# Optimization experiments

Measured on AMD Instinct MI355X. Metric: run time of the kernel, lower is better.

Reference implementation:

```python
import math
import numpy as np
import jax
import jax.numpy as jnp
from jax import lax

D_MODEL = 1024
BATCH = 4
SEQ = 8192
DEPTH = 2

GRID_W = 64
CTX_LEN = 256
N_EVEN = (DEPTH + 1) // 2
N_ODD = DEPTH // 2
N_MOD = 9
DN_ALPHA = float((2 * DEPTH) ** 0.25)
DN_BETA = float((8 * DEPTH) ** -0.25)
LN_EPS = 1e-6
RMS_EPS = 1e-6
SUBLN_EPS = 1e-5
ROPE_BASE = 10000.0
Q_BLOCK = 128
NEG_INF = -1e30

D_FF = 2816

A_HEADS = 8
A_NOPE = 64
A_ROPE = 32
A_V = 64
A_Q_RANK = 256
A_KV_RANK = 128
A_SCALE = float((A_NOPE + A_ROPE) ** -0.5)
A_WIDTH = A_HEADS * A_V

B_HEADS = 4
B_HD = 64
B_SCALE = float(B_HD ** -0.5)
B_QK = B_HEADS * 2 * B_HD
B_WIDTH = B_HEADS * 2 * B_HD

C_GROUPS = 4
C_WINDOWS = (2, 4, 8, 16)
C_GW = 128
C_WIDTH = C_GROUPS * C_GW

D_HEADS = 8
D_HD = 64
D_SCALE = float(D_HD ** -0.5)
D_WIDTH = D_HEADS * D_HD
NA_ROWS = 8
NA_COLS = 16

EV_Q_COLS = A_Q_RANK + B_QK
EV_KV_COLS = A_KV_RANK + A_ROPE + B_QK + B_QK
EV_COLS = EV_Q_COLS + EV_KV_COLS
EV_MIX = A_WIDTH + B_WIDTH
OD_Q_COLS = C_WIDTH + D_WIDTH
OD_COLS = OD_Q_COLS + 2 * D_WIDTH
OD_MIX = C_WIDTH + D_WIDTH


def layer_norm(x, g, b):
    xf = x.astype(jnp.float32)
    mu = jnp.mean(xf, -1, keepdims=True)
    var = jnp.mean(jnp.square(xf - mu), -1, keepdims=True)
    y = (xf - mu) * lax.rsqrt(var + LN_EPS)
    return (y * g.astype(jnp.float32) + b.astype(jnp.float32)).astype(x.dtype)


def rms_norm(x, g, eps=RMS_EPS):
    xf = x.astype(jnp.float32)
    y = xf * lax.rsqrt(jnp.mean(jnp.square(xf), -1, keepdims=True) + eps)
    return (y * g.astype(jnp.float32)).astype(x.dtype)


def modulate(x, shift, scale):
    return x * (1 + scale) + shift


def post_norm(x, y, g, b):
    return layer_norm(DN_ALPHA * x + y, g, b)


def swiglu(h, w_gate, w_up, w_down):
    return (jax.nn.silu(h @ w_gate) * (h @ w_up)) @ w_down


def axial_rope_tables(n, rot_dim):
    t = jnp.arange(n, dtype=jnp.int32)
    row = (t // GRID_W).astype(jnp.float32)
    col = (t % GRID_W).astype(jnp.float32)
    quarter = rot_dim // 4
    inv = ROPE_BASE ** (-jnp.arange(quarter, dtype=jnp.float32) / quarter)
    ang_r = row[:, None] * inv[None, :]
    ang_c = col[:, None] * inv[None, :]
    ang = jnp.concatenate([ang_r, ang_r, ang_c, ang_c], -1)
    return jnp.cos(ang), jnp.sin(ang)


def maybe_rope(x, tables):
    if tables is None:
        return x
    cos, sin = tables
    if x.ndim == 4:
        cos, sin = cos[:, None, :], sin[:, None, :]
    xf = x.astype(jnp.float32)
    x1, x2, x3, x4 = jnp.split(xf, 4, axis=-1)
    rot = jnp.concatenate([-x2, x1, -x4, x3], -1)
    return (xf * cos + rot * sin).astype(x.dtype)


def softmax_f32(s, scale):
    return jax.nn.softmax(s.astype(jnp.float32) * scale, axis=-1)


def softmax_attend(q, k, v, scale):
    p = softmax_f32(jnp.einsum('bqhd,bkhd->bhqk', q, k), scale)
    return jnp.einsum('bhqk,bkhd->bqhd', p.astype(v.dtype), v)


def mla_attend(q_nope, q_pe, k_nope, k_pe, v):
    s = jnp.einsum('bqhd,bkhd->bhqk', q_nope, k_nope) + jnp.einsum('bqhr,bkr->bhqk', q_pe, k_pe)
    p = softmax_f32(s, A_SCALE)
    return jnp.einsum('bhqk,bkhd->bqhd', p.astype(v.dtype), v)


def diff_attend(q1, q2, k1, k2, v, lam, lam_init, g_sub):
    p1 = softmax_f32(jnp.einsum('bqhd,bkhd->bhqk', q1, k1), B_SCALE)
    p2 = softmax_f32(jnp.einsum('bqhd,bkhd->bhqk', q2, k2), B_SCALE)
    o = jnp.einsum('bhqk,bkhd->bqhd', (p1 - lam * p2).astype(v.dtype), v)
    return rms_norm(o, g_sub, SUBLN_EPS) * (1.0 - lam_init)


def sweep_query_blocks(fn, *qs):
    b, n = qs[0].shape[:2]
    nb = n // Q_BLOCK
    blocks = tuple(jnp.moveaxis(q.reshape((b, nb, Q_BLOCK) + q.shape[2:]), 1, 0) for q in qs)
    out = lax.map(lambda blk: fn(*blk), blocks)
    out = jnp.moveaxis(out, 0, 1)
    return out.reshape((b, n) + out.shape[3:])


def even_queries(qp, g_qlat, w_uq, rope_a, rope_b):
    b, n, _ = qp.shape
    q = (rms_norm(qp[..., :A_Q_RANK], g_qlat) @ w_uq).reshape(b, n, A_HEADS, A_NOPE + A_ROPE)
    bq = qp[..., A_Q_RANK:].reshape(b, n, B_HEADS, 2, B_HD)
    return (q[..., :A_NOPE], maybe_rope(q[..., A_NOPE:], rope_a),
            maybe_rope(bq[..., 0, :], rope_b), maybe_rope(bq[..., 1, :], rope_b))


def even_keys(kp, g_kvlat, w_ukv, rope_a, rope_b):
    b, n, _ = kp.shape
    kv = (rms_norm(kp[..., :A_KV_RANK], g_kvlat) @ w_ukv).reshape(b, n, A_HEADS, A_NOPE + A_V)
    k_pe = maybe_rope(kp[..., A_KV_RANK:A_KV_RANK + A_ROPE], rope_a)
    o = A_KV_RANK + A_ROPE
    bk = kp[..., o:o + B_QK].reshape(b, n, B_HEADS, 2, B_HD)
    v_b = kp[..., o + B_QK:].reshape(b, n, B_HEADS, 2 * B_HD)
    return (kv[..., :A_NOPE], k_pe, kv[..., A_NOPE:],
            maybe_rope(bk[..., 0, :], rope_b), maybe_rope(bk[..., 1, :], rope_b), v_b)


def even_mixer(h, hc, w_in, w_out, g_qlat, g_kvlat, w_uq, w_ukv, lam_vec, g_sub, lam_init, ctx_out):
    b, n, _ = h.shape
    m = hc.shape[1]
    rope_a = axial_rope_tables(n, A_ROPE)
    rope_b = axial_rope_tables(n, B_HD)
    lv = lam_vec.astype(jnp.float32)
    lam = jnp.exp(jnp.sum(lv[0] * lv[1])) - jnp.exp(jnp.sum(lv[2] * lv[3])) + lam_init
    p = h @ w_in
    pc = hc @ (w_in if ctx_out else w_in[:, EV_Q_COLS:])
    keys_ctx = even_keys(pc[..., -EV_KV_COLS:], g_kvlat, w_ukv, None, None)
    keys_lat = even_keys(p[..., EV_Q_COLS:], g_kvlat, w_ukv, rope_a, rope_b)
    kn, kpe, va, k1, k2, vb = [jnp.concatenate([kl, kc], axis=1) for kl, kc in zip(keys_lat, keys_ctx)]

    def block(qn, qpe, q1, q2):
        bq = qn.shape[1]
        oa = mla_attend(qn, qpe, kn, kpe, va).reshape(b, bq, A_WIDTH)
        ob = diff_attend(q1, q2, k1, k2, vb, lam, lam_init, g_sub).reshape(b, bq, B_WIDTH)
        return jnp.concatenate([oa, ob], -1)

    y = sweep_query_blocks(block, *even_queries(p[..., :EV_Q_COLS], g_qlat, w_uq, rope_a, rope_b)) @ w_out
    if not ctx_out:
        return y, None
    kn_c, kpe_c, va_c, k1_c, k2_c, vb_c = keys_ctx
    qn_c, qpe_c, q1_c, q2_c = even_queries(pc[..., :EV_Q_COLS], g_qlat, w_uq, None, None)
    oa_c = mla_attend(qn_c, qpe_c, kn_c, kpe_c, va_c).reshape(b, m, A_WIDTH)
    ob_c = diff_attend(q1_c, q2_c, k1_c, k2_c, vb_c, lam, lam_init, g_sub).reshape(b, m, B_WIDTH)
    yc = jnp.concatenate([oa_c, ob_c], -1) @ w_out
    return y, yc


def window_mean(u, w):
    n = u.shape[1]
    left = w // 2
    right = w - 1 - left
    t = np.arange(n)
    lo = np.clip(t - left, 0, n)
    hi = np.clip(t + right + 1, 0, n)
    uf = u.astype(jnp.float32)
    csum = jnp.concatenate([jnp.zeros_like(uf[:, :1]), jnp.cumsum(uf, axis=1)], axis=1)
    cnt = jnp.asarray(hi - lo, jnp.float32)
    return ((csum[:, hi] - csum[:, lo]) / cnt[None, :, None]).astype(u.dtype)


def multiscale_pool(u, w_pool, pool_scale):
    b, n, _ = u.shape
    ug = u.reshape(b, n, C_GROUPS, C_GW)
    pooled = jnp.stack([window_mean(ug[:, :, g], w) for g, w in enumerate(C_WINDOWS)], axis=2) - ug
    return jnp.einsum('bngc,gcd->bngd', pooled, w_pool).reshape(b, n, C_WIDTH) * pool_scale


def neighbourhood_attend(q, k, v, k_ctx, v_ctx, rpb):
    b, n, h, d = q.shape
    rows = n // GRID_W
    wr = min(NA_ROWS, rows)
    rs = np.clip(np.arange(rows) - wr // 2, 0, rows - wr)
    j = np.arange(GRID_W)
    cs = np.clip(j - NA_COLS // 2, 0, GRID_W - NA_COLS)
    col_valid = (j[None, :] >= cs[:, None]) & (j[None, :] < cs[:, None] + NA_COLS)
    col_idx = np.clip(j[None, :] - j[:, None] + NA_COLS - 1, 0, 2 * NA_COLS - 2)
    q_rows = jnp.moveaxis(q.reshape(b, rows, GRID_W, h, d), 1, 0)
    k_grid = k.reshape(b, rows, GRID_W, h, d)
    v_grid = v.reshape(b, rows, GRID_W, h, d)
    nk = wr * GRID_W

    def row_fn(args):
        q_r, r, r0 = args
        k_blk = lax.dynamic_slice_in_dim(k_grid, r0, wr, axis=1).reshape(b, nk, h, d)
        v_blk = lax.dynamic_slice_in_dim(v_grid, r0, wr, axis=1).reshape(b, nk, h, d)
        row_off = r0 + jnp.arange(wr, dtype=jnp.int32) - r + NA_ROWS - 1
        bias = rpb[:, row_off[:, None, None], col_idx[None]].astype(jnp.float32)
        bias = jnp.where(col_valid[None, None], bias, NEG_INF)
        bias = bias.transpose(0, 2, 1, 3).reshape(h, GRID_W, nk)
        s_nb = jnp.einsum('bqhd,bkhd->bhqk', q_r, k_blk).astype(jnp.float32) * D_SCALE + bias
        s_cx = jnp.einsum('bqhd,bkhd->bhqk', q_r, k_ctx).astype(jnp.float32) * D_SCALE
        p = jax.nn.softmax(jnp.concatenate([s_nb, s_cx], -1), axis=-1).astype(v.dtype)
        return (jnp.einsum('bhqk,bkhd->bqhd', p[..., :nk], v_blk)
                + jnp.einsum('bhqk,bkhd->bqhd', p[..., nk:], v_ctx))

    out = lax.map(row_fn, (q_rows, jnp.arange(rows, dtype=jnp.int32), jnp.asarray(rs, jnp.int32)))
    return jnp.moveaxis(out, 0, 1).reshape(b, n, h, d)


def odd_mixer(h, hc, w_in, w_out, w_pool, pool_scale, rpb, ctx_out):
    b, n, _ = h.shape
    m = hc.shape[1]
    p = h @ w_in
    pc = hc @ (w_in if ctx_out else w_in[:, OD_Q_COLS:])
    q = p[..., C_WIDTH:OD_Q_COLS].reshape(b, n, D_HEADS, D_HD)
    k = p[..., OD_Q_COLS:OD_Q_COLS + D_WIDTH].reshape(b, n, D_HEADS, D_HD)
    v = p[..., OD_Q_COLS + D_WIDTH:].reshape(b, n, D_HEADS, D_HD)
    k_c = pc[..., -2 * D_WIDTH:-D_WIDTH].reshape(b, m, D_HEADS, D_HD)
    v_c = pc[..., -D_WIDTH:].reshape(b, m, D_HEADS, D_HD)
    y_pool = multiscale_pool(p[..., :C_WIDTH], w_pool, pool_scale)
    y_na = neighbourhood_attend(q, k, v, k_c, v_c, rpb).reshape(b, n, D_WIDTH)
    y = jnp.concatenate([y_pool, y_na], -1) @ w_out
# ... rest of the reference not shown
```

## Files before the change

### kernel.hip

```cpp
#include <hip/hip_runtime.h>
#include <hip/hip_cooperative_groups.h>
#include <cstdio>
#include <cstdint>
namespace cg = cooperative_groups;

#ifndef COOP
#define COOP 1
#endif

#define DI __device__ __forceinline__
typedef unsigned short bf16_t;
typedef short bf16x8 __attribute__((ext_vector_type(8)));
typedef short s16x4 __attribute__((ext_vector_type(4)));
typedef __bf16 bfx4 __attribute__((ext_vector_type(4)));
typedef __bf16 bfx2 __attribute__((ext_vector_type(2)));
typedef float f32x2 __attribute__((ext_vector_type(2)));
typedef float f32x4 __attribute__((ext_vector_type(4)));
typedef float f32x16 __attribute__((ext_vector_type(16)));
typedef unsigned u32x2 __attribute__((ext_vector_type(2)));
typedef unsigned u32x4 __attribute__((ext_vector_type(4)));
#define LDS_AS __attribute__((address_space(3)))

constexpr int DM = 1024, NB = 4, SEQ = 8192, CTX = 256, DFF = 2816;
constexpr int RL = NB * SEQ, RC = NB * CTX, RT = RL + RC;
constexpr int NK = SEQ + CTX;
constexpr float ALPHA = 1.41421356237f;
constexpr float LOG2E = 1.4426950408889634f;
constexpr float QA_SCALE = 0.10206207261596575f * LOG2E;
constexpr float QB_SCALE = 0.125f * LOG2E;
constexpr float QD_SCALE = 0.125f * LOG2E;
constexpr int NTHR = 512, NWAVE = NTHR / 64;

constexpr size_t SZ_WGU = 1024ull * 5632 * 2, SZ_WD = 2816ull * 1024 * 2;
constexpr size_t OFF_WGU = 0;
constexpr size_t OFF_WD = OFF_WGU + 4 * SZ_WGU;
constexpr size_t OFF_EVIN = OFF_WD + 4 * SZ_WD;
constexpr size_t OFF_EVOUT = OFF_EVIN + 1024ull * 2048 * 2;
constexpr size_t OFF_UQ = OFF_EVOUT + 1024ull * 1024 * 2;
constexpr size_t OFF_UKV = OFF_UQ + 256ull * 768 * 2;
constexpr size_t OFF_ODIN = OFF_UKV + 128ull * 1024 * 2;
constexpr size_t OFF_ODOUT = OFF_ODIN + 1024ull * 2048 * 2;
constexpr size_t OFF_POOL = OFF_ODOUT + 1024ull * 1024 * 2;
constexpr size_t OFF_MOD = OFF_POOL + 512ull * 512 * 2;
constexpr size_t OFF_TAR = OFF_MOD + 2ull * 5 * 9216 * 4;
constexpr size_t OFF_TAC = OFF_TAR + 128 * 8 * 8;
constexpr size_t OFF_TBR = OFF_TAC + 64 * 8 * 8;
constexpr size_t OFF_TBC = OFF_TBR + 128 * 16 * 8;
constexpr size_t OFF_LAM = OFF_TBC + 64 * 16 * 8;
constexpr size_t OFF_BAR = OFF_LAM + 256;
constexpr size_t OFF_X = OFF_BAR + 256;
constexpr size_t OFF_XM = OFF_X + (size_t)RT * 1024 * 4;
constexpr size_t OFF_HID = OFF_XM + (size_t)RT * 1024 * 2;
constexpr size_t WS_NEED = OFF_HID + (size_t)RT * DFF * 2;
constexpr size_t SZ_H96 = (size_t)NB * 8 * NK * 96 * 2, SZ_H64 = (size_t)NB * 8 * NK * 64 * 2;
constexpr size_t HOFF_QA = 0, HOFF_KA = SZ_H96, HOFF_VA = 2 * SZ_H96, HOFF_QB = HOFF_VA + SZ_H64, HOFF_QN = HOFF_QB + SZ_H64;
static_assert(HOFF_QN + (size_t)RT * 256 * 2 <= (size_t)RT * DFF * 2, "HID region overflow");
constexpr size_t HOFF_U = 0, HOFF_PL = SZ_H64, HOFF_QD = 2 * SZ_H64, HOFF_KD = 3 * SZ_H64, HOFF_VD = 4 * SZ_H64;
constexpr size_t OOFF_KB = 0, OOFF_VB = SZ_H64, OOFF_KVN = 2 * SZ_H64;
static_assert(OOFF_KVN + (size_t)RT * 128 * 2 <= (size_t)RL * 1024 * 4, "d_out region overflow");

struct Params {
    const float* in[24];
    float* out;
    char* ws;
};

DI int ltid() { int t = threadIdx.x; asm volatile("" : "+v"(t)); return t; }
DI int lbid() { int t = blockIdx.x; asm volatile("" : "+s"(t)); return t; }
DI unsigned pk2(float a, float b) { f32x2 v = {a, b}; bfx2 r = __builtin_convertvector(v, bfx2); return __builtin_bit_cast(unsigned, r); }
DI float bf2f(unsigned short u) { return __uint_as_float(((unsigned)u) << 16); }
DI float bflo(unsigned u) { return __uint_as_float(u << 16); }
DI float bfhi(unsigned u) { return __uint_as_float(u & 0xffff0000u); }
DI float silu_f(float x) { return x * __builtin_amdgcn_rcpf(1.f + __expf(-x)); }
DI f32x16 mfma32(bf16x8 a, bf16x8 b, f32x16 c) { return __builtin_amdgcn_mfma_f32_32x32x16_bf16(a, b, c, 0, 0, 0); }
DI s16x4 tr_read(const char* p) { bfx4 r = __builtin_amdgcn_ds_read_tr16_b64_v4bf16((LDS_AS bfx4*)p); return __builtin_bit_cast(s16x4, r); }
DI bf16x8 cat8(s16x4 lo, s16x4 hi) { return __builtin_shufflevector(lo, hi, 0, 1, 2, 3, 4, 5, 6, 7); }

struct RowInfo { int b, j, s; bool lat; };
DI RowInfo rowinfo(int row) {
    RowInfo r;
    if (row < RL) { r.b = row >> 13; r.j = row & 8191; r.s = r.b; r.lat = true; }
    else { int rc = row - RL; r.b = rc >> 8; r.j = 8192 + (rc & 255); r.s = 4; r.lat = false; }
    return r;
}
DI void store16(bf16_t* dst32, const f32x16& v, float sc, int hh) {
#pragma unroll
    for (int q4 = 0; q4 < 4; ++q4) {
        u32x2 w; w.x = pk2(v[4 * q4] * sc, v[4 * q4 + 1] * sc); w.y = pk2(v[4 * q4 + 2] * sc, v[4 * q4 + 3] * sc);
        *(u32x2*)(dst32 + 8 * q4 + 4 * hh) = w;
    }
}
DI f32x16 ropeB(const f32x16& v, const f32x2* tab, int hh) {
    f32x16 o;
#pragma unroll
    for (int r = 0; r < 8; ++r) {
        const int i = (r & 3) + 8 * (r >> 2) + 4 * hh;
        const f32x2 cs = tab[i];
        o[r] = v[r] * cs.x - v[r + 8] * cs.y;
        o[r + 8] = v[r + 8] * cs.x + v[r] * cs.y;
    }
    return o;
}
DI f32x16 ropeA(const f32x16& v, const f32x2* tr, const f32x2* tc, int hh) {
    f32x16 o;
#pragma unroll
    for (int r = 0; r < 4; ++r) {
        const int i = 4 * hh + r;
        const f32x2 a = tr[i], c = tc[i];
        o[r] = v[r] * a.x - v[r + 4] * a.y;
        o[r + 4] = v[r + 4] * a.x + v[r] * a.y;
        o[8 + r] = v[8 + r] * c.x - v[12 + r] * c.y;
        o[12 + r] = v[12 + r] * c.x + v[8 + r] * c.y;
    }
    return o;
}

constexpr int GA_S = 144, GB_S = 576;
constexpr int GSTAGE = 256 * GA_S + 64 * GB_S;
constexpr int GEMM_LDS = 2 * GSTAGE;

template <int BM, class Epi>
DI void gemm_tile(const bf16_t* __restrict__ A, int lda, const bf16_t* __restrict__ B, int ldb, int K, int row0, int col0, const Epi& epi, char* smem) {
    constexpr int MI = BM / 64, NA_ = BM / 64;
    const int tid = ltid(), lane = tid & 63, wave = tid >> 6, wm = wave >> 2, wn = wave & 3;
    const int l31 = lane & 31, hh = lane >> 5, q = (lane & 15) >> 2, p = lane & 3, nblk = (lane >> 4) & 1;
    f32x16 acc[MI][2];
#pragma unroll
    for (int i = 0; i < MI; ++i)
// ... 15 lines not shown
    __syncthreads();
#pragma unroll
    for (int i = 0; i < NA_; ++i) *(u32x4*)(smem + aw + 64 * i * GA_S) = ra[i];
#pragma unroll
    for (int i = 0; i < 4; ++i) *(u32x4*)(smem + bw + 16 * i * GB_S) = rb[i];
    if (nk > 1) {
#pragma unroll
        for (int i = 0; i < NA_; ++i) ra[i] = *(const u32x4*)(ag + 64 + (size_t)(64 * i) * lda);
#pragma unroll
        for (int i = 0; i < 4; ++i) rb[i] = *(const u32x4*)(bg + (size_t)(64 + 16 * i) * ldb);
    }
    __syncthreads();
    for (int kt = 0; kt < nk; ++kt) {
        const char* cur = smem + (kt & 1) * GSTAGE;
        char* nxt = smem + ((kt & 1) ^ 1) * GSTAGE;
        const bool w1 = kt + 1 < nk, l2 = kt + 2 < nk;
        const bf16_t* a2 = ag + (size_t)(kt + 2) * 64; const bf16_t* b2 = bg + (size_t)(kt + 2) * 64 * ldb;
#pragma unroll
        for (int s = 0; s < 4; ++s) {
            bf16x8 xf[MI], wf[2];
#pragma unroll
            for (int mi = 0; mi < MI; ++mi) xf[mi] = *(const bf16x8*)(cur + xoff + mi * 32 * GA_S + s * 32);
#pragma unroll
            for (int ni = 0; ni < 2; ++ni) {
                const char* wp = cur + woff + s * 16 * GB_S + ni * 64;
                wf[ni] = cat8(tr_read(wp), tr_read(wp + 4 * GB_S));
            }
#pragma unroll
            for (int mi = 0; mi < MI; ++mi)
#pragma unroll
                for (int ni = 0; ni < 2; ++ni) acc[mi][ni] = mfma32(wf[ni], xf[mi], acc[mi][ni]);
            if (w1) {
                if (s < NA_) *(u32x4*)(nxt + aw + 64 * s * GA_S) = ra[s];
                *(u32x4*)(nxt + bw + 16 * s * GB_S) = rb[s];
            }
            if (l2) {
                if (s < NA_) ra[s] = *(const u32x4*)(a2 + (size_t)(64 * s) * lda);
                rb[s] = *(const u32x4*)(b2 + (size_t)(16 * s) * ldb);
            }
            __builtin_amdgcn_sched_barrier(0);
        }
        __syncthreads();
    }
#pragma unroll
    for (int mi = 0; mi < MI; ++mi) epi(acc[mi][0], acc[mi][1], row0 + wm * (BM / 2) + mi * 32 + l31, col0 + wn * 64, hh);
}

template <class Epi>
DI void gemm_phase(const bf16_t* A, int lda, const bf16_t* B, int ldb, int N, int K, const Epi& epi, char* smem) {
    const int nt = N >> 8, small = (RC / 128) * nt;
    const int bid = lbid(), G = gridDim.x;
    if ((G & 7) == 0) {
        const int xcd = bid & 7, loc = bid >> 3, per = G >> 3, mine = (RL / 256 / 8) * nt;
        for (int i = loc; i < mine; i += per) gemm_tile<256>(A, lda, B, ldb, K, ((i & 15) * 8 + xcd) * 256, (i >> 4) * 256, epi, smem);
    } else {
        const int big = (RL / 256) * nt;
        for (int t = bid; t < big; t += G) gemm_tile<256>(A, lda, B, ldb, K, (t / nt) * 256, (t % nt) * 256, epi, smem);
    }
    for (int u = bid; u < small; u += G) gemm_tile<128>(A, lda, B, ldb, K, RL + (u / nt) * 128, (u % nt) * 256, epi, smem);
}

struct EpiSwiglu {
    bf16_t* hid;
    DI void operator()(const f32x16& a0, const f32x16& a1, int row, int cbase, int hh) const {
        bf16_t* dst = hid + (size_t)row * DFF + (cbase >> 1) + 4 * hh;
#pragma unroll
        for (int q4 = 0; q4 < 4; ++q4) {
            float h[4];
#pragma unroll
            for (int j = 0; j < 4; ++j) h[j] = silu_f(a0[4 * q4 + j]) * a1[4 * q4 + j];
            u32x2 w; w.x = pk2(h[0], h[1]); w.y = pk2(h[2], h[3]);
            *(u32x2*)(dst + 8 * q4) = w;
        }
    }
};
struct EpiResid {
    const float* res_lat; const float* res_ctx; float* X; const float* gate; float coef;
    DI void operator()(const f32x16& a0, const f32x16& a1, int row, int cbase, int hh) const {
        const int s = row < RL ? (row >> 13) : 4;
        const float* rp = row < RL ? res_lat + (size_t)row * 1024 : res_ctx + (size_t)(row - RL) * 1024;
        const float* gp = gate + s * 9216;
        float* xp = X + (size_t)row * 1024;
#pragma unroll
        for (int ni = 0; ni < 2; ++ni)
#pragma unroll
            for (int q4 = 0; q4 < 4; ++q4) {
                const int c = cbase + ni * 32 + 8 * q4 + 4 * hh;
                const f32x4 r = *(const f32x4*)(rp + c), g = *(const f32x4*)(gp + c);
                f32x4 z;
#pragma unroll
                for (int j = 0; j < 4; ++j) z[j] = ALPHA * r[j] + coef * g[j] * (ni ? a1[4 * q4 + j] : a0[4 * q4 + j]);
                *(f32x4*)(xp + c) = z;
            }
    }
};
struct EpiEvIn {
    bf16_t *QN, *QB, *KVN, *KA, *KB, *VB; const f32x2 *tAr, *tAc, *tBr, *tBc;
    DI void operator()(const f32x16& a0, const f32x16& a1, int row, int cbase, int hh) const {
        const RowInfo ri = rowinfo(row);
        const int gr = (ri.j >> 6) & 127, gc = ri.j & 63;
#pragma unroll
        for (int ni = 0; ni < 2; ++ni) {
            const int g = (cbase >> 5) + ni;
            const f32x16& v = ni ? a1 : a0;
            if (g < 8) store16(QN + (size_t)row * 256 + g * 32, v, 1.f, hh);
            else if (g < 24) {
                const int hv = (g - 8) >> 1, half = (g - 8) & 1;
// ... 27 lines not shown
            store16(QA + ((size_t)(ri.b * 8 + h) * NK + ri.j) * 96 + part * 32, w, QA_SCALE, hh);
        }
    }
};
struct EpiUKV {
    bf16_t *KA, *VA;
    DI void operator()(const f32x16& a0, const f32x16& a1, int row, int cbase, int hh) const {
        const RowInfo ri = rowinfo(row);
#pragma unroll
        for (int ni = 0; ni < 2; ++ni) {
            const int g = (cbase >> 5) + ni, h = g >> 2, part = g & 3;
            const size_t tk = (size_t)(ri.b * 8 + h) * NK + ri.j;
            if (part < 2) store16(KA + tk * 96 + part * 32, ni ? a1 : a0, 1.f, hh);
            else store16(VA + tk * 64 + (part - 2) * 32, ni ? a1 : a0, 1.f, hh);
        }
    }
};
struct EpiOdIn {
    bf16_t *U, *QD, *KD, *VD;
    DI void operator()(const f32x16& a0, const f32x16& a1, int row, int cbase, int hh) const {
        const RowInfo ri = rowinfo(row);
#pragma unroll
        for (int ni = 0; ni < 2; ++ni) {
            const int g = (cbase >> 5) + ni;
            const f32x16& v = ni ? a1 : a0;
            if (g < 16) store16(U + (size_t)row * 512 + g * 32, v, 1.f, hh);
            else {
                const int gg = (g - 16) & 15, h = gg >> 1, half = gg & 1;
                const size_t off = ((size_t)(ri.b * 8 + h) * NK + ri.j) * 64 + half * 32;
                if (g < 32) store16(QD + off, v, QD_SCALE, hh);
                else if (g < 48) store16(KD + off, v, 1.f, hh);
                else store16(VD + off, v, 1.f, hh);
            }
        }
    }
};
struct EpiPool {
    bf16_t* CC; const float* pscale; int gidx;
    DI void operator()(const f32x16& a0, const f32x16& a1, int row, int cbase, int hh) const {
#pragma unroll
        for (int ni = 0; ni < 2; ++ni)
#pragma unroll
            for (int q4 = 0; q4 < 4; ++q4) {
                const int c = gidx * 128 + cbase + ni * 32 + 8 * q4 + 4 * hh;
                const f32x4 s = *(const f32x4*)(pscale + c);
                const f32x16& v = ni ? a1 : a0;
                u32x2 w; w.x = pk2(v[4 * q4] * s[0], v[4 * q4 + 1] * s[1]); w.y = pk2(v[4 * q4 + 2] * s[2], v[4 * q4 + 3] * s[3]);
                *(u32x2*)(CC + (size_t)row * 1024 + c) = w;
            }
    }
};

constexpr int ATT_LDS = 64 * (96 + 8) * 2 + 64 * (128 * 2 + 64);
constexpr int RPB_OFF = ATT_LDS;
constexpr int SMEM_BYTES = GEMM_LDS;

struct NAInfo { int qr; int kstart; };

template <int DQK, int DV, bool NA>
DI void attend(const bf16_t* __restrict__ Q, int q0, const bf16_t* __restrict__ Kb, const bf16_t* __restrict__ Vb,
               int s0, int n0, int s1, int n1, f32x16 (&o)[DV / 32], char* smem, NAInfo na) {
    constexpr int KS = (DQK + 8) * 2, VS = DV * 2 + 64;
    constexpr int KCH = DQK / 8, KN = (64 * KCH + NTHR - 1) / NTHR, VCH = DV / 8, VN = (64 * VCH + NTHR - 1) / NTHR;
    constexpr int NS = DQK / 16, NDT = DV / 32;
    const int tid = ltid(), lane = tid & 63, wave = tid >> 6;
    const int l31 = lane & 31, hh = lane >> 5, q = (lane & 15) >> 2, p = lane & 3, dblk = (lane >> 4) & 1;
    char* sK = smem; char* sV = smem + 64 * KS;
    bf16x8 qf[NS];
    {
        const bf16_t* qp = Q + (size_t)(q0 + wave * 32 + l31) * DQK + hh * 8;
#pragma unroll
        for (int s = 0; s < NS; ++s) qf[s] = *(const bf16x8*)(qp + s * 16);
    }
#pragma unroll
    for (int d = 0; d < NDT; ++d)
#pragma unroll
        for (int r = 0; r < 16; ++r) o[d][r] = 0.f;
    float m = -INFINITY, l = 0.f;
    u32x4 rk[KN], rv[VN];
    const int nt = n0 + n1;
    auto gload = [&](int t) {
        const int j0 = t < n0 ? s0 + t * 64 : s1 + (t - n0) * 64;
#pragma unroll
        for (int i = 0; i < KN; ++i) { const int id = tid + NTHR * i, row = id / KCH, ch = id - row * KCH; if (id < 64 * KCH) rk[i] = *(const u32x4*)(Kb + (size_t)(j0 + row) * DQK + ch * 8); }
#pragma unroll
        for (int i = 0; i < VN; ++i) { const int id = tid + NTHR * i, row = id / VCH, ch = id - row * VCH; if (id < 64 * VCH) rv[i] = *(const u32x4*)(Vb + (size_t)(j0 + row) * DV + ch * 8); }
    };
    gload(0);
    int qc = 0, cs = 0, rs = 0;
    if (NA) { qc = (wave & 1) * 32 + l31; cs = min(max(qc - 8, 0), 48); rs = min(max(na.qr - 4, 0), 120); }
    const float* rpb = (const float*)(smem + RPB_OFF);
    for (int t = 0; t < nt; ++t) {
        __syncthreads();
#pragma unroll
        for (int i = 0; i < KN; ++i) { const int id = tid + NTHR * i, row = id / KCH, ch = id - row * KCH; if (id < 64 * KCH) *(u32x4*)(sK + row * KS + ch * 16) = rk[i]; }
#pragma unroll
        for (int i = 0; i < VN; ++i) { const int id = tid + NTHR * i, row = id / VCH, ch = id - row * VCH; if (id < 64 * VCH) *(u32x4*)(sV + row * VS + ch * 16) = rv[i]; }
        __syncthreads();
        if (t + 1 < nt) gload(t + 1);
        __builtin_amdgcn_sched_barrier(0);
        bool active = true; int kr = 0;
        if (NA && t < n0) { kr = na.kstart + t; active = (kr >= rs) && (kr < rs + 8); }
        if (active) {
#pragma unroll 1
            for (int sub = 0; sub < 2; ++sub) {
                f32x16 st;
#pragma unroll
                for (int r = 0; r < 16; ++r) st[r] = 0.f;
#pragma unroll
                for (int s = 0; s < NS; ++s) {
                    const bf16x8 kf = *(const bf16x8*)(sK + (sub * 32 + l31) * KS + (s * 16 + hh * 8) * 2);
                    st = mfma32(kf, qf[s], st);
                }
                if (NA && t < n0) {
                    const float* brow = rpb + (kr - na.qr + 7) * 31 + 15 - qc;
#pragma unroll
                    for (int r = 0; r < 16; ++r) {
                        const int kc = sub * 32 + (r & 3) + 8 * (r >> 2) + 4 * hh;
                        const bool valid = (kc >= cs) && (kc < cs + 16);
                        const int bi = valid ? kc : cs;
                        const float bias = brow[bi];
                        st[r] = valid ? st[r] + bias : -INFINITY;
                    }
                }
                float mx = st[0];
#pragma unroll
                for (int r = 1; r < 16; ++r) mx = fmaxf(mx, st[r]);
                mx = fmaxf(mx, __shfl_xor(mx, 32));
                float muse;
                if (NA) {
                    const float mnew = fmaxf(m, mx);
                    muse = (mnew == -INFINITY) ? 0.f : mnew;
                    const float alpha = __builtin_amdgcn_exp2f(m - muse);
                    m = mnew;
                    l *= alpha;
#pragma unroll
                    for (int d = 0; d < NDT; ++d)
#pragma unroll
                        for (int r = 0; r < 16; ++r) o[d][r] *= alpha;
                } else {
                    if (__builtin_amdgcn_ballot_w64(mx > m + 8.f) != 0) {
                        const float mnew = fmaxf(m, mx);
                        const float alpha = __builtin_amdgcn_exp2f(m - mnew);
                        m = mnew;
                        l *= alpha;
#pragma unroll
                        for (int d = 0; d < NDT; ++d)
#pragma unroll
                            for (int r = 0; r < 16; ++r) o[d][r] *= alpha;
                    }
                    muse = m;
                }
                float rsum = 0.f;
#pragma unroll
                for (int r = 0; r < 16; ++r) { st[r] = __builtin_amdgcn_exp2f(st[r] - muse); rsum += st[r]; }
                l += rsum;
                bf16x8 pf[2];
#pragma unroll
                for (int s2 = 0; s2 < 2; ++s2) {
                    u32x4 w;
                    w.x = pk2(st[8 * s2], st[8 * s2 + 1]); w.y = pk2(st[8 * s2 + 2], st[8 * s2 + 3]);
                    w.z = pk2(st[8 * s2 + 4], st[8 * s2 + 5]); w.w = pk2(st[8 * s2 + 6], st[8 * s2 + 7]);
                    pf[s2] = __builtin_bit_cast(bf16x8, w);
                }
#pragma unroll
                for (int d = 0; d < NDT; ++d)
#pragma unroll
                    for (int s2 = 0; s2 < 2; ++s2) {
                        const char* vp = sV + (sub * 32 + 16 * s2 + 4 * hh + q) * VS + (d * 32 + dblk * 16 + 4 * p) * 2;
                        const bf16x8 vf = cat8(tr_read(vp), tr_read(vp + 8 * VS));
                        o[d] = mfma32(vf, pf[s2], o[d]);
                    }
            }
        }
    }
    l += __shfl_xor(l, 32);
    const float inv = 1.f / l;
#pragma unroll
    for (int d = 0; d < NDT; ++d)
#pragma unroll
        for (int r = 0; r < 16; ++r) o[d][r] *= inv;
}

DI int qrow_of(int b, int j) { return j < SEQ ? b * SEQ + j : RL + b * CTX + (j - SEQ); }

DI void even_attention_phase(const Params& P, char* smem) {
    char* ws = P.ws; char* hid = ws + OFF_HID; char* ob = (char*)P.out;
    const bf16_t* QA = (const bf16_t*)(hid + HOFF_QA); const bf16_t* KA = (const bf16_t*)(hid + HOFF_KA); const bf16_t* VA = (const bf16_t*)(hid + HOFF_VA);
    const bf16_t* QB = (const bf16_t*)(hid + HOFF_QB); const bf16_t* KB = (const bf16_t*)(ob + OOFF_KB); const bf16_t* VB = (const bf16_t*)(ob + OOFF_VB);
    bf16_t* CC = (bf16_t*)(ws + OFF_XM);
    const float lam = *(const float*)(ws + OFF_LAM);
    const float* gsub = P.in[18];
    const int lane = ltid() & 63, wave = ltid() >> 6, l31 = lane & 31, hh = lane >> 5;
    constexpr int NQT = 33, NDIFF = NB * 4 * NQT, NMLA = NB * 8 * NQT;
    NAInfo na; na.qr = 0; na.kstart = 0;
    unsigned* wq = (unsigned*)(ws + OFF_BAR + 128);
    volatile int* slot = (volatile int*)(smem + 36000);
    for (;;) {
        __syncthreads();
        if (ltid() == 0) *slot = (int)atomicAdd(wq, 1u);
        __syncthreads();
        const int u = *slot;
        if (u >= NDIFF + NMLA) break;
        if (u < NDIFF) {
            const int qt = u % NQT, bh = u / NQT, h = bh & 3, b = bh >> 2;
            const int q0 = qt < 32 ? qt * 256 : SEQ;
            const int s0 = qt < 32 ? 0 : SEQ, n0 = qt < 32 ? NK / 64 : CTX / 64;
            const bf16_t* V = VB + (size_t)(b * 4 + h) * NK * 128;
            f32x16 o[4];
            attend<64, 128, false>(QB + (size_t)(b * 8 + 2 * h) * NK * 64, q0, KB + (size_t)(b * 8 + 2 * h) * NK * 64, V, s0, n0, 0, 0, o, smem, na);
            const int row = qrow_of(b, q0 + wave * 32 + l31);
            bf16_t* dst = CC + (size_t)row * 1024 + 512 + h * 128;
#pragma unroll
            for (int d = 0; d < 4; ++d) store16(dst + d * 32, o[d], 1.f, hh);
            f32x16 o2[4];
            attend<64, 128, false>(QB + (size_t)(b * 8 + 2 * h + 1) * NK * 64, q0, KB + (size_t)(b * 8 + 2 * h + 1) * NK * 64, V, s0, n0, 0, 0, o2, smem, na);
            float ss = 0.f;
#pragma unroll
            for (int d = 0; d < 4; ++d)
#pragma unroll
                for (int q4 = 0; q4 < 4; ++q4) {
                    const u32x2 w = *(const volatile u32x2*)(dst + d * 32 + 8 * q4 + 4 * hh);
                    const float a0 = bflo(w.x) - lam * o2[d][4 * q4], a1 = bfhi(w.x) - lam * o2[d][4 * q4 + 1], a2 = bflo(w.y) - lam * o2[d][4 * q4 + 2], a3 = bfhi(w.y) - lam * o2[d][4 * q4 + 3];
                    o[d][4 * q4] = a0; o[d][4 * q4 + 1] = a1; o[d][4 * q4 + 2] = a2; o[d][4 * q4 + 3] = a3;
                    ss += (a0 * a0 + a1 * a1) + (a2 * a2 + a3 * a3);
                }
            ss += __shfl_xor(ss, 32);
            const float rn = rsqrtf(ss * (1.f / 128.f) + 1e-5f) * 0.8f;
#pragma unroll
            for (int d = 0; d < 4; ++d)
#pragma unroll
                for (int q4 = 0; q4 < 4; ++q4) {
                    const int c = d * 32 + 8 * q4 + 4 * hh;
                    const f32x4 g = *(const f32x4*)(gsub + c);
                    u32x2 w; w.x = pk2(o[d][4 * q4] * rn * g[0], o[d][4 * q4 + 1] * rn * g[1]); w.y = pk2(o[d][4 * q4 + 2] * rn * g[2], o[d][4 * q4 + 3] * rn * g[3]);
                    *(u32x2*)(dst + c) = w;
                }
        } else {
            const int v = u - NDIFF, qt = v % NQT, bh = v / NQT, h = bh & 7, b = bh >> 3;
            const int q0 = qt < 32 ? qt * 256 : SEQ;
            const int s0 = qt < 32 ? 0 : SEQ, n0 = qt < 32 ? NK / 64 : CTX / 64;
            f32x16 o[2];
            attend<96, 64, false>(QA + (size_t)(b * 8 + h) * NK * 96, q0, KA + (size_t)(b * 8 + h) * NK * 96, VA + (size_t)(b * 8 + h) * NK * 64, s0, n0, 0, 0, o, smem, na);
            const int row = qrow_of(b, q0 + wave * 32 + l31);
            bf16_t* dst = CC + (size_t)row * 1024 + h * 64;
#pragma unroll
            for (int d = 0; d < 2; ++d) store16(dst + d * 32, o[d], 1.f, hh);
        }
    }
}

DI void odd_attention_phase(const Params& P, char* smem) {
    char* ws = P.ws; char* hid = ws + OFF_HID;
    const bf16_t* QD = (const bf16_t*)(hid + HOFF_QD); const bf16_t* KD = (const bf16_t*)(hid + HOFF_KD); const bf16_t* VD = (const bf16_t*)(hid + HOFF_VD);
    bf16_t* CC = (bf16_t*)(ws + OFF_XM);
    const float* rpbg = P.in[23];
    const int lane = ltid() & 63, wave = ltid() >> 6, l31 = lane & 31, hh = lane >> 5;
    float* rpbl = (float*)(smem + RPB_OFF);
    constexpr int NU = NB * 8 * 32;
    for (int u = lbid(); u < NU; u += gridDim.x) {
        const int rp = u & 31, bh = u >> 5, h = bh & 7, b = bh >> 3;
        __syncthreads();
        for (int i = ltid(); i < 465; i += NTHR) rpbl[i] = rpbg[h * 465 + i] * LOG2E;
        const int r0 = rp * 4;
        NAInfo na; na.qr = r0 + (wave >> 1);
        const int rs0 = min(max(r0 - 4, 0), 120);
        na.kstart = min(rs0, 117);
        f32x16 o[2];
        const size_t hb = (size_t)(b * 8 + h) * NK * 64;
        attend<64, 64, true>(QD + hb, r0 * 64, KD + hb, VD + hb, na.kstart * 64, 11, SEQ, CTX / 64, o, smem, na);
        const int row = b * SEQ + r0 * 64 + wave * 32 + l31;
        bf16_t* dst = CC + (size_t)row * 1024 + 512 + h * 64;
#pragma unroll
        for (int d = 0; d < 2; ++d) store16(dst + d * 32, o[d], 1.f, hh);
    }
}

DI void cvt8(bf16_t* dst, const float* src, float sc) {
    const f32x4 a = *(const f32x4*)src, b = *(const f32x4*)(src + 4);
    u32x4 w; w.x = pk2(a[0] * sc, a[1] * sc); w.y = pk2(a[2] * sc, a[3] * sc); w.z = pk2(b[0] * sc, b[1] * sc); w.w = pk2(b[2] * sc, b[3] * sc);
// ... 45 lines not shown
    float* sc = (float*)smem;
    float* red = sc + 5 * 1024;
    const int tid = ltid(), jj = tid & 31, ig = tid >> 5;
    __syncthreads();
    for (int i = tid; i < 5 * 1024; i += NTHR) { const float v = i < 4096 ? P.in[1][i] : P.in[3][i - 4096]; sc[i] = v / (1.f + expf(-v)); }
    __syncthreads();
    for (int u = lbid(); u < 576; u += gridDim.x) {
        const int l = u / 288, j0 = (u % 288) * 32;
        float a[5] = {0.f, 0.f, 0.f, 0.f, 0.f};
        const float* w = P.in[4] + (size_t)l * 1024 * 9216 + (size_t)(ig * 64) * 9216 + j0 + jj;
        for (int i0 = 0; i0 < 64; i0 += 8) {
            float wv[8];
#pragma unroll
            for (int k = 0; k < 8; ++k) wv[k] = w[(size_t)(i0 + k) * 9216];
#pragma unroll
            for (int k = 0; k < 8; ++k)
#pragma unroll
                for (int s2 = 0; s2 < 5; ++s2) a[s2] += sc[s2 * 1024 + ig * 64 + i0 + k] * wv[k];
        }
#pragma unroll
        for (int s2 = 0; s2 < 5; ++s2) red[(ig * 5 + s2) * 32 + jj] = a[s2];
        __syncthreads();
        if (tid < 160) {
            const int s2 = tid >> 5, j = tid & 31;
            float v = P.in[5][l * 9216 + j0 + j];
#pragma unroll
            for (int g = 0; g < 16; ++g) v += red[(g * 5 + s2) * 32 + j];
            ((float*)(ws + OFF_MOD))[(size_t)(l * 5 + s2) * 9216 + j0 + j] = v;
        }
        __syncthreads();
    }
}

DI void phase_pro_b(const Params& P) {
    char* ws = P.ws; bf16_t* XM = (bf16_t*)(ws + OFF_XM); const float* MOD = (const float*)(ws + OFF_MOD);
    const size_t gtid = (size_t)lbid() * NTHR + ltid(), gstride = (size_t)gridDim.x * NTHR;
    for (size_t i = gtid; i < (size_t)RT * 128; i += gstride) {
        const int row = (int)(i >> 7), c = (int)(i & 127) * 8;
        const float* src = row < RL ? P.in[0] + (size_t)row * 1024 + c : P.in[2] + (size_t)(row - RL) * 1024 + c;
        const int s = row < RL ? (row >> 13) : 4;
        const float* sh = MOD + (size_t)s * 9216 + c; const float* scl = sh + 1024;
        unsigned w[4];
#pragma unroll
        for (int hf = 0; hf < 2; ++hf) {
            const f32x4 x = *(const f32x4*)(src + 4 * hf), a = *(const f32x4*)(sh + 4 * hf), g = *(const f32x4*)(scl + 4 * hf);
            w[2 * hf] = pk2(x[0] * (1.f + g[0]) + a[0], x[1] * (1.f + g[1]) + a[1]);
            w[2 * hf + 1] = pk2(x[2] * (1.f + g[2]) + a[2], x[3] * (1.f + g[3]) + a[3]);
        }
        u32x4 o = {w[0], w[1], w[2], w[3]};
        *(u32x4*)(XM + (size_t)row * 1024 + c) = o;
    }
}

DI void phase_ln(const Params& P, int l, int which, int lnext, int mshift, bool final_) {
    char* ws = P.ws; float* X = (float*)(ws + OFF_X); bf16_t* XM = (bf16_t*)(ws + OFF_XM); const float* MOD = (const float*)(ws + OFF_MOD);
    const float* g = P.in[6] + (l * 3 + which) * 1024; const float* bb = P.in[7] + (l * 3 + which) * 1024;
    const int lane = ltid() & 63, wave = ltid() >> 6;
    const int nrows = final_ ? RL : RT;
    for (int row = lbid() * NWAVE + wave; row < nrows; row += gridDim.x * NWAVE) {
        float* xp = X + (size_t)row * 1024;
        f32x4 v[4]; float s = 0.f;
#pragma unroll
        for (int i = 0; i < 4; ++i) { v[i] = *(const f32x4*)(xp + (i * 64 + lane) * 4); s += (v[i][0] + v[i][1]) + (v[i][2] + v[i][3]); }
#pragma unroll
        for (int o = 32; o >= 1; o >>= 1) s += __shfl_xor(s, o);
        const float mu = s * (1.f / 1024.f);
        float qv = 0.f;
#pragma unroll
        for (int i = 0; i < 4; ++i)
#pragma unroll
            for (int j = 0; j < 4; ++j) { const float d = v[i][j] - mu; qv += d * d; }
#pragma unroll
        for (int o = 32; o >= 1; o >>= 1) qv += __shfl_xor(qv, o);
        const float rstd = rsqrtf(qv * (1.f / 1024.f) + 1e-6f);
        const int sidx = row < RL ? (row >> 13) : 4;
        const float* sh = MOD + (size_t)(lnext * 5 + sidx) * 9216 + mshift * 1024; const float* scl = sh + 1024;
#pragma unroll
        for (int i = 0; i < 4; ++i) {
            const int c = (i * 64 + lane) * 4;
            const f32x4 gg = *(const f32x4*)(g + c), b4 = *(const f32x4*)(bb + c);
            f32x4 y;
#pragma unroll
            for (int j = 0; j < 4; ++j) y[j] = (v[i][j] - mu) * rstd * gg[j] + b4[j];
            if (final_) { *(f32x4*)(P.out + (size_t)row * 1024 + c) = y; }
            else {
                *(f32x4*)(xp + c) = y;
                const f32x4 a = *(const f32x4*)(sh + c), sg = *(const f32x4*)(scl + c);
                u32x2 w; w.x = pk2(y[0] * (1.f + sg[0]) + a[0], y[1] * (1.f + sg[1]) + a[1]); w.y = pk2(y[2] * (1.f + sg[2]) + a[2], y[3] * (1.f + sg[3]) + a[3]);
                *(u32x2*)(XM + (size_t)row * 1024 + c) = w;
            }
        }
    }
}

DI void phase_ev_rms(const Params& P) {
    char* ws = P.ws; bf16_t* QN = (bf16_t*)(ws + OFF_HID + HOFF_QN); bf16_t* KVN = (bf16_t*)((char*)P.out + OOFF_KVN);
    const int lane = ltid() & 63, wave = ltid() >> 6;
    for (int row = lbid() * NWAVE + wave; row < RT; row += gridDim.x * NWAVE) {
        {
            u32x2* p = (u32x2*)(QN + (size_t)row * 256 + lane * 4); const u32x2 w = *p;
            float a = bflo(w.x), b = bfhi(w.x), c = bflo(w.y), d = bfhi(w.y);
            float s = a * a + b * b + c * c + d * d;
#pragma unroll
            for (int o = 32; o >= 1; o >>= 1) s += __shfl_xor(s, o);
            const float r = rsqrtf(s * (1.f / 256.f) + 1e-6f);
            u32x2 o2; o2.x = pk2(a * r, b * r); o2.y = pk2(c * r, d * r); *p = o2;
        }
        {
            unsigned* p = (unsigned*)(KVN + (size_t)row * 128 + lane * 2); const unsigned w = *p;
            float a = bflo(w), b = bfhi(w);
            float s = a * a + b * b;
#pragma unroll
            for (int o = 32; o >= 1; o >>= 1) s += __shfl_xor(s, o);
            const float r = rsqrtf(s * (1.f / 128.f) + 1e-6f);
            *p = pk2(a * r, b * r);
        }
    }
}

DI void phase_od_pool(const Params& P) {
    char* ws = P.ws; const bf16_t* U = (const bf16_t*)(ws + OFF_HID + HOFF_U); bf16_t* PL = (bf16_t*)(ws + OFF_HID + HOFF_PL);
    const size_t gtid = (size_t)lbid() * NTHR + ltid(), gstride = (size_t)gridDim.x * NTHR;
    for (size_t i = gtid; i < (size_t)RT * 64; i += gstride) {
        const int row = (int)(i >> 6), c = (int)(i & 63) * 8, grp = c >> 7;
        const int w = 2 << grp, left = w >> 1, right = w - 1 - left;
        int base, n, t;
        if (row < RL) { base = row & ~8191; n = SEQ; t = row & 8191; } else { const int rc = row - RL; base = RL + (rc & ~255); n = CTX; t = rc & 255; }
        const int lo = max(t - left, 0), hi = min(t + right + 1, n);
        float acc[8] = {0.f, 0.f, 0.f, 0.f, 0.f, 0.f, 0.f, 0.f};
        for (int tt = lo; tt < hi; ++tt) {
            const u32x4 v = *(const u32x4*)(U + (size_t)(base + tt) * 512 + c);
            acc[0] += bflo(v.x); acc[1] += bfhi(v.x); acc[2] += bflo(v.y); acc[3] += bfhi(v.y); acc[4] += bflo(v.z); acc[5] += bfhi(v.z); acc[6] += bflo(v.w); acc[7] += bfhi(v.w);
        }
        const float ic = 1.f / (float)(hi - lo);
        const u32x4 s = *(const u32x4*)(U + (size_t)row * 512 + c);
        u32x4 o;
        o.x = pk2(acc[0] * ic - bflo(s.x), acc[1] * ic - bfhi(s.x)); o.y = pk2(acc[2] * ic - bflo(s.y), acc[3] * ic - bfhi(s.y));
        o.z = pk2(acc[4] * ic - bflo(s.z), acc[5] * ic - bfhi(s.z)); o.w = pk2(acc[6] * ic - bflo(s.w), acc[7] * ic - bfhi(s.w));
        *(u32x4*)(PL + (size_t)row * 512 + c) = o;
    }
}

constexpr int NPHASE = 25;

DI void run_phase(const Params& P, int ph, char* smem) {
// ... 105 lines not shown
```

Before: 7.679 ms.

## Double-buffer attention K/V tiles, rework GEMM tile swizzle, batch LayerNorm rows

The attention loop now double-buffers K/V tiles in LDS, writing tile t+1 and prefetching t+2 while computing on t, which removes one barrier per tile. For non-NA attention, the running max is folded into the score accumulator init, so the subtraction happens inside the MFMA. Lane-32 reductions now use permlane32_swap instead of shuffles. The GEMM tile order is swizzled into 4x8 row/column groups for L2 reuse. LayerNorm processes 4 rows per wave to raise memory-level parallelism. In exchange, LDS use doubles, register pressure rises, and the folded max changes numerics slightly.

```diff
diff --git a/kernel.hip b/kernel.hip
--- a/kernel.hip
+++ b/kernel.hip
@@ -74,6 +74,8 @@
 DI float silu_f(float x) { return x * __builtin_amdgcn_rcpf(1.f + __expf(-x)); }
 DI f32x16 mfma32(bf16x8 a, bf16x8 b, f32x16 c) { return __builtin_amdgcn_mfma_f32_32x32x16_bf16(a, b, c, 0, 0, 0); }
 DI s16x4 tr_read(const char* p) { bfx4 r = __builtin_amdgcn_ds_read_tr16_b64_v4bf16((LDS_AS bfx4*)p); return __builtin_bit_cast(s16x4, r); }
+DI float xor32_max(float x) { const unsigned u = __float_as_uint(x); auto r = __builtin_amdgcn_permlane32_swap(u, u, false, false); return fmaxf(__uint_as_float(r[0]), __uint_as_float(r[1])); }
+DI float xor32_sum(float x) { const unsigned u = __float_as_uint(x); auto r = __builtin_amdgcn_permlane32_swap(u, u, false, false); return __uint_as_float(r[0]) + __uint_as_float(r[1]); }
 DI bf16x8 cat8(s16x4 lo, s16x4 hi) { return __builtin_shufflevector(lo, hi, 0, 1, 2, 3, 4, 5, 6, 7); }
 
 struct RowInfo { int b, j, s; bool lat; };
@@ -195,7 +197,13 @@
     const int bid = lbid(), G = gridDim.x;
     if ((G & 7) == 0) {
         const int xcd = bid & 7, loc = bid >> 3, per = G >> 3, mine = (RL / 256 / 8) * nt;
-        for (int i = loc; i < mine; i += per) gemm_tile<256>(A, lda, B, ldb, K, ((i & 15) * 8 + xcd) * 256, (i >> 4) * 256, epi, smem);
+        for (int i = loc; i < mine; i += per) {
+            const int cg = i >> 7, rem = i & 127, cw = min(8, nt - cg * 8);
+            int pg, w;
+            if (cw == 8) { pg = rem >> 5; w = rem & 31; } else { const int rr = i - cg * 128; pg = rr / (4 * cw); w = rr - pg * 4 * cw; }
+            const int pl = pg * 4 + (w & 3), cl = cg * 8 + (w >> 2);
+            gemm_tile<256>(A, lda, B, ldb, K, (pl * 8 + xcd) * 256, cl * 256, epi, smem);
+        }
     } else {
         const int big = (RL / 256) * nt;
         for (int t = bid; t < big; t += G) gemm_tile<256>(A, lda, B, ldb, K, (t / nt) * 256, (t % nt) * 256, epi, smem);
@@ -329,7 +337,7 @@
 };
 
 constexpr int ATT_LDS = 64 * (96 + 8) * 2 + 64 * (128 * 2 + 64);
-constexpr int RPB_OFF = ATT_LDS;
+constexpr int RPB_OFF = 2 * ATT_LDS;
 constexpr int SMEM_BYTES = GEMM_LDS;
 
 struct NAInfo { int qr; int kstart; };
@@ -342,7 +350,6 @@
     constexpr int NS = DQK / 16, NDT = DV / 32;
     const int tid = ltid(), lane = tid & 63, wave = tid >> 6;
     const int l31 = lane & 31, hh = lane >> 5, q = (lane & 15) >> 2, p = lane & 3, dblk = (lane >> 4) & 1;
-    char* sK = smem; char* sV = smem + 64 * KS;
     bf16x8 qf[NS];
     {
         const bf16_t* qp = Q + (size_t)(q0 + wave * 32 + l31) * DQK + hh * 8;
@@ -353,37 +360,45 @@
     for (int d = 0; d < NDT; ++d)
 #pragma unroll
         for (int r = 0; r < 16; ++r) o[d][r] = 0.f;
-    float m = -INFINITY, l = 0.f;
+    float m = NA ? -INFINITY : 0.f, l = 0.f;
+    f32x16 cinit;
+#pragma unroll
+    for (int r = 0; r < 16; ++r) cinit[r] = 0.f;
     u32x4 rk[KN], rv[VN];
     const int nt = n0 + n1;
     auto gload = [&](int t) {
         const int j0 = t < n0 ? s0 + t * 64 : s1 + (t - n0) * 64;
 #pragma unroll
-        for (int i = 0; i < KN; ++i) { const int id = tid + NTHR * i, row = id / KCH, ch = id - row * KCH; if (id < 64 * KCH) rk[i] = *(const u32x4*)(Kb + (size_t)(j0 + row) * DQK + ch * 8); }
-#pragma unroll
-        for (int i = 0; i < VN; ++i) { const int id = tid + NTHR * i, row = id / VCH, ch = id - row * VCH; if (id < 64 * VCH) rv[i] = *(const u32x4*)(Vb + (size_t)(j0 + row) * DV + ch * 8); }
+        for (int i = 0; i < KN; ++i) { int id = tid + NTHR * i; if (id >= 64 * KCH) id -= 64 * KCH; const int row = id / KCH, ch = id - row * KCH; rk[i] = *(const u32x4*)(Kb + (size_t)(j0 + row) * DQK + ch * 8); }
+#pragma unroll
+        for (int i = 0; i < VN; ++i) { int id = tid + NTHR * i; if (id >= 64 * VCH) id -= 64 * VCH; const int row = id / VCH, ch = id - row * VCH; rv[i] = *(const u32x4*)(Vb + (size_t)(j0 + row) * DV + ch * 8); }
     };
     gload(0);
     int qc = 0, cs = 0, rs = 0;
     if (NA) { qc = (wave & 1) * 32 + l31; cs = min(max(qc - 8, 0), 48); rs = min(max(na.qr - 4, 0), 120); }
     const float* rpb = (const float*)(smem + RPB_OFF);
+    auto lwrite = [&](char* stg) {
+#pragma unroll
+        for (int i = 0; i < KN; ++i) { int id = tid + NTHR * i; if (id >= 64 * KCH) id -= 64 * KCH; const int row = id / KCH, ch = id - row * KCH; *(u32x4*)(stg + row * KS + ch * 16) = rk[i]; }
+#pragma unroll
+        for (int i = 0; i < VN; ++i) { int id = tid + NTHR * i; if (id >= 64 * VCH) id -= 64 * VCH; const int row = id / VCH, ch = id - row * VCH; *(u32x4*)(stg + 64 * KS + row * VS + ch * 16) = rv[i]; }
+    };
+    __syncthreads();
+    lwrite(smem);
+    if (nt > 1) gload(1);
+    __syncthreads();
     for (int t = 0; t < nt; ++t) {
-        __syncthreads();
-#pragma unroll
-        for (int i = 0; i < KN; ++i) { const int id = tid + NTHR * i, row = id / KCH, ch = id - row * KCH; if (id < 64 * KCH) *(u32x4*)(sK + row * KS + ch * 16) = rk[i]; }
-#pragma unroll
-        for (int i = 0; i < VN; ++i) { const int id = tid + NTHR * i, row = id / VCH, ch = id - row * VCH; if (id < 64 * VCH) *(u32x4*)(sV + row * VS + ch * 16) = rv[i]; }
-        __syncthreads();
-        if (t + 1 < nt) gload(t + 1);
-        __builtin_amdgcn_sched_barrier(0);
+        const char* sK = smem + (t & 1) * ATT_LDS; const char* sV = sK + 64 * KS;
         bool active = true; int kr = 0;
         if (NA && t < n0) { kr = na.kstart + t; active = (kr >= rs) && (kr < rs + 8); }
         if (active) {
 #pragma unroll 1
             for (int sub = 0; sub < 2; ++sub) {
                 f32x16 st;
-#pragma unroll
-                for (int r = 0; r < 16; ++r) st[r] = 0.f;
+                if (NA) {
+#pragma unroll
+                    for (int r = 0; r < 16; ++r) st[r] = 0.f;
+                } else st = cinit;
 #pragma unroll
                 for (int s = 0; s < NS; ++s) {
                     const bf16x8 kf = *(const bf16x8*)(sK + (sub * 32 + l31) * KS + (s * 16 + hh * 8) * 2);
@@ -403,11 +418,11 @@
                 float mx = st[0];
 #pragma unroll
                 for (int r = 1; r < 16; ++r) mx = fmaxf(mx, st[r]);
-                mx = fmaxf(mx, __shfl_xor(mx, 32));
-                float muse;
+                mx = xor32_max(mx);
+                float rsum = 0.f;
                 if (NA) {
                     const float mnew = fmaxf(m, mx);
-                    muse = (mnew == -INFINITY) ? 0.f : mnew;
+                    const float muse = (mnew == -INFINITY) ? 0.f : mnew;
                     const float alpha = __builtin_amdgcn_exp2f(m - muse);
                     m = mnew;
                     l *= alpha;
@@ -415,22 +430,25 @@
                     for (int d = 0; d < NDT; ++d)
 #pragma unroll
                         for (int r = 0; r < 16; ++r) o[d][r] *= alpha;
+#pragma unroll
+                    for (int r = 0; r < 16; ++r) { st[r] = __builtin_amdgcn_exp2f(st[r] - muse); rsum += st[r]; }
                 } else {
-                    if (__builtin_amdgcn_ballot_w64(mx > m + 8.f) != 0) {
-                        const float mnew = fmaxf(m, mx);
-                        const float alpha = __builtin_amdgcn_exp2f(m - mnew);
-                        m = mnew;
+                    const bool first = (t == 0) && (sub == 0);
+                    if (first || __builtin_amdgcn_ballot_w64(mx > 8.f) != 0) {
+                        const float delta = first ? mx : fmaxf(mx, 0.f);
+                        const float alpha = first ? 1.f : __builtin_amdgcn_exp2f(-delta);
+                        m += delta;
                         l *= alpha;
 #pragma unroll
                         for (int d = 0; d < NDT; ++d)
 #pragma unroll
                             for (int r = 0; r < 16; ++r) o[d][r] *= alpha;
+#pragma unroll
+                        for (int r = 0; r < 16; ++r) { st[r] -= delta; cinit[r] = -m; }
                     }
-                    muse = m;
+#pragma unroll
+                    for (int r = 0; r < 16; ++r) { st[r] = __builtin_amdgcn_exp2f(st[r]); rsum += st[r]; }
                 }
-                float rsum = 0.f;
-#pragma unroll
-                for (int r = 0; r < 16; ++r) { st[r] = __builtin_amdgcn_exp2f(st[r] - muse); rsum += st[r]; }
                 l += rsum;
                 bf16x8 pf[2];
 #pragma unroll
@@ -450,8 +468,11 @@
                     }
             }
         }
-    }
-    l += __shfl_xor(l, 32);
+        if (t + 1 < nt) lwrite(smem + ((t & 1) ^ 1) * ATT_LDS);
+        if (t + 2 < nt) gload(t + 2);
+        __syncthreads();
+    }
+    l = xor32_sum(l);
     const float inv = 1.f / l;
 #pragma unroll
     for (int d = 0; d < NDT; ++d)
@@ -472,7 +493,7 @@
     constexpr int NQT = 33, NDIFF = NB * 4 * NQT, NMLA = NB * 8 * NQT;
     NAInfo na; na.qr = 0; na.kstart = 0;
     unsigned* wq = (unsigned*)(ws + OFF_BAR + 128);
-    volatile int* slot = (volatile int*)(smem + 36000);
+    volatile int* slot = (volatile int*)(smem + 2 * ATT_LDS + 2048);
     for (;;) {
         __syncthreads();
         if (ltid() == 0) *slot = (int)atomicAdd(wq, 1u);
@@ -502,7 +523,7 @@
                     o[d][4 * q4] = a0; o[d][4 * q4 + 1] = a1; o[d][4 * q4 + 2] = a2; o[d][4 * q4 + 3] = a3;
                     ss += (a0 * a0 + a1 * a1) + (a2 * a2 + a3 * a3);
                 }
-            ss += __shfl_xor(ss, 32);
+            ss = xor32_sum(ss);
             const float rn = rsqrtf(ss * (1.f / 128.f) + 1e-5f) * 0.8f;
 #pragma unroll
             for (int d = 0; d < 4; ++d)
@@ -654,45 +675,69 @@
     }
 }
 
-DI void phase_ln(const Params& P, int l, int which, int lnext, int mshift, bool final_) {
+struct LnSpec { int l, which, lnext, mshift; bool final_; unsigned* cnt; };
+template <int NR>
+DI void ln_rows(const Params& P, const LnSpec& sp, int row, int stride, int lane) {
     char* ws = P.ws; float* X = (float*)(ws + OFF_X); bf16_t* XM = (bf16_t*)(ws + OFF_XM); const float* MOD = (const float*)(ws + OFF_MOD);
-    const float* g = P.in[6] + (l * 3 + which) * 1024; const float* bb = P.in[7] + (l * 3 + which) * 1024;
-    const int lane = ltid() & 63, wave = ltid() >> 6;
-    const int nrows = final_ ? RL : RT;
-    for (int row = lbid() * NWAVE + wave; row < nrows; row += gridDim.x * NWAVE) {
-        float* xp = X + (size_t)row * 1024;
-        f32x4 v[4]; float s = 0.f;
-#pragma unroll
-        for (int i = 0; i < 4; ++i) { v[i] = *(const f32x4*)(xp + (i * 64 + lane) * 4); s += (v[i][0] + v[i][1]) + (v[i][2] + v[i][3]); }
-#pragma unroll
-        for (int o = 32; o >= 1; o >>= 1) s += __shfl_xor(s, o);
-        const float mu = s * (1.f / 1024.f);
-        float qv = 0.f;
+    const float* g = P.in[6] + (sp.l * 3 + sp.which) * 1024; const float* bb = P.in[7] + (sp.l * 3 + sp.which) * 1024;
+    f32x4 v[NR][4]; float s[NR], qv[NR];
+#pragma unroll
+    for (int k = 0; k < NR; ++k) {
+        const float* xp = X + (size_t)(row + k * stride) * 1024;
+#pragma unroll
+        for (int i = 0; i < 4; ++i) v[k][i] = *(const f32x4*)(xp + (i * 64 + lane) * 4);
+    }
+#pragma unroll
+    for (int k = 0; k < NR; ++k) {
+        s[k] = 0.f;
+#pragma unroll
+        for (int i = 0; i < 4; ++i) s[k] += (v[k][i][0] + v[k][i][1]) + (v[k][i][2] + v[k][i][3]);
+    }
+#pragma unroll
+    for (int o = 32; o >= 1; o >>= 1)
+#pragma unroll
+        for (int k = 0; k < NR; ++k) s[k] += __shfl_xor(s[k], o);
+#pragma unroll
+    for (int k = 0; k < NR; ++k) {
+        s[k] *= (1.f / 1024.f); qv[k] = 0.f;
 #pragma unroll
         for (int i = 0; i < 4; ++i)
 #pragma unroll
-            for (int j = 0; j < 4; ++j) { const float d = v[i][j] - mu; qv += d * d; }
-#pragma unroll
-        for (int o = 32; o >= 1; o >>= 1) qv += __shfl_xor(qv, o);
-        const float rstd = rsqrtf(qv * (1.f / 1024.f) + 1e-6f);
-        const int sidx = row < RL ? (row >> 13) : 4;
-        const float* sh = MOD + (size_t)(lnext * 5 + sidx) * 9216 + mshift * 1024; const float* scl = sh + 1024;
+            for (int j = 0; j < 4; ++j) { const float d = v[k][i][j] - s[k]; qv[k] += d * d; }
+    }
+#pragma unroll
+    for (int o = 32; o >= 1; o >>= 1)
+#pragma unroll
+        for (int k = 0; k < NR; ++k) qv[k] += __shfl_xor(qv[k], o);
+#pragma unroll
+    for (int k = 0; k < NR; ++k) {
+        const int r = row + k * stride;
+        const float mu = s[k], rstd = rsqrtf(qv[k] * (1.f / 1024.f) + 1e-6f);
+        const int sidx = r < RL ? (r >> 13) : 4;
+        const float* sh = MOD + (size_t)(sp.lnext * 5 + sidx) * 9216 + sp.mshift * 1024; const float* scl = sh + 1024;
+        float* xp = X + (size_t)r * 1024;
 #pragma unroll
         for (int i = 0; i < 4; ++i) {
             const int c = (i * 64 + lane) * 4;
             const f32x4 gg = *(const f32x4*)(g + c), b4 = *(const f32x4*)(bb + c);
             f32x4 y;
 #pragma unroll
-            for (int j = 0; j < 4; ++j) y[j] = (v[i][j] - mu) * rstd * gg[j] + b4[j];
-            if (final_) { *(f32x4*)(P.out + (size_t)row * 1024 + c) = y; }
+            for (int j = 0; j < 4; ++j) y[j] = (v[k][i][j] - mu) * rstd * gg[j] + b4[j];
+            if (sp.final_) { *(f32x4*)(P.out + (size_t)r * 1024 + c) = y; }
             else {
                 *(f32x4*)(xp + c) = y;
                 const f32x4 a = *(const f32x4*)(sh + c), sg = *(const f32x4*)(scl + c);
                 u32x2 w; w.x = pk2(y[0] * (1.f + sg[0]) + a[0], y[1] * (1.f + sg[1]) + a[1]); w.y = pk2(y[2] * (1.f + sg[2]) + a[2], y[3] * (1.f + sg[3]) + a[3]);
-                *(u32x2*)(XM + (size_t)row * 1024 + c) = w;
+                *(u32x2*)(XM + (size_t)r * 1024 + c) = w;
             }
         }
     }
+}
+DI void phase_ln(const Params& P, int l, int which, int lnext, int mshift, bool final_) {
+    const LnSpec sp{l, which, lnext, mshift, final_, nullptr};
+    const int lane = ltid() & 63, wave = ltid() >> 6;
+    const int nq = (final_ ? RL : RT) / 4;
+    for (int q = lbid() * NWAVE + wave; q < nq; q += gridDim.x * NWAVE) ln_rows<4>(P, sp, 4 * q, 1, lane);
 }
 
 DI void phase_ev_rms(const Params& P) {
```

New measurement: 7.326 ms. -4.6%, faster.
